# Optimization experiments

Measured on AMD Instinct MI355X. Metric: run time of the kernel, lower is better.

## Reference

```python
"""Two-layer hybrid bidirectional encoder trunk.

Layer 0 (even): RMSNorm -> one combined input projection partitioned among
  mixer A (short gated depthwise width-3 centred convolution, LFM2 style) and
  mixer B (chunked gMLP spatial gating unit, 128x128 position-mixing matrix per
  head group, full matrix since non-causal); each branch multiplied by its own
  SiLU gate path; branches concatenated -> one output projection -> residual.
Layer 1 (odd): RMSNorm -> one combined input projection partitioned among
  mixer C (RWKV-7 time mixing, forward and backward scans with separate
  token-shift / decay / in-context-rate parameters, summed) and mixer D
  (FNet-style real part of the 2-D DFT over (positions, group channels) followed
  by a per-group linear map); SiLU gates; concat -> output projection -> residual.
Final RMSNorm.

Input  x: (BATCH, SEQ, D_MODEL) float32
Output  : (BATCH, SEQ, D_MODEL)
"""
import jax, jax.numpy as jnp
from jax import lax

D_MODEL = 1024
BATCH = 2
SEQ = 8192
DEPTH = 2

N_EVEN = (DEPTH + 1) // 2
N_ODD = DEPTH // 2
RMS_EPS = 1e-6
A_WIDTH = D_MODEL
CONV_WIDTH = 3
B_WIDTH = D_MODEL
B_GROUPS = 8
CHUNK = 128
SGU_LN_EPS = 1e-5
C_WIDTH = D_MODEL
C_HEAD_DIM = 64
C_HEADS = C_WIDTH // C_HEAD_DIM
DECAY_LORA = 64
AAA_LORA = 64
GN_EPS = 64e-5
RWKV_STREAM = 3 * C_WIDTH + DECAY_LORA + AAA_LORA
RWKV_SPLITS = (C_WIDTH, 2 * C_WIDTH, 3 * C_WIDTH, 3 * C_WIDTH + DECAY_LORA)
D_WIDTH = D_MODEL // 2
D_GROUPS = 4
D_GROUP_DIM = D_WIDTH // D_GROUPS
EVEN_PROJ = 4 * A_WIDTH + 3 * B_WIDTH
EVEN_SPLITS = (A_WIDTH, 2 * A_WIDTH, 3 * A_WIDTH, 4 * A_WIDTH,
               4 * A_WIDTH + B_WIDTH, 4 * A_WIDTH + 2 * B_WIDTH)
ODD_PROJ = RWKV_STREAM + C_WIDTH + 2 * D_WIDTH
ODD_SPLITS = (RWKV_STREAM, RWKV_STREAM + C_WIDTH, RWKV_STREAM + C_WIDTH + D_WIDTH)


def rms_norm(x, g):
    xf = x.astype(jnp.float32)
    y = xf * lax.rsqrt(jnp.mean(xf * xf, axis=-1, keepdims=True) + RMS_EPS)
    return (y * g.astype(jnp.float32)).astype(x.dtype)


def layer_norm(x, g, b, eps):
    xf = x.astype(jnp.float32)
    mu = jnp.mean(xf, axis=-1, keepdims=True)
    var = jnp.mean(jnp.square(xf - mu), axis=-1, keepdims=True)
    y = (xf - mu) * lax.rsqrt(var + eps)
    return (y * g + b).astype(x.dtype)


def shift_prev(p):
    pad = [(0, 0)] * (p.ndim - 2) + [(1, 0), (0, 0)]
    return jnp.pad(p, pad)[..., :-1, :]


def shift_next(p):
    pad = [(0, 0)] * (p.ndim - 2) + [(0, 1), (0, 0)]
    return jnp.pad(p, pad)[..., 1:, :]


def short_conv_branch(h, gate_b, gate_c, conv_w):
    xc = gate_c * h
    y = conv_w[0] * shift_prev(xc) + conv_w[1] * xc + conv_w[2] * shift_next(xc)
    return gate_b * y


def chunked_sgu_branch(u, v, ln_g, ln_b, w_s, b_s):
    bsz, s, c = v.shape
    vn = layer_norm(v, ln_g, ln_b, SGU_LN_EPS)
    vc = vn.reshape(bsz, s // CHUNK, CHUNK, B_GROUPS, c // B_GROUPS)
    mixed = jnp.einsum('gij,bnjgd->bnigd', w_s, vc) + b_s.T[:, :, None]
    return u * mixed.reshape(bsz, s, c)


def wkv7_step(state, inp):
    r, w, k, v, a, b = inp
    sa = jnp.einsum('...ij,...j->...i', state, a)
    state = (state * w[..., None, :] + sa[..., :, None] * b[..., None, :]
             + v[..., :, None] * k[..., None, :])
    y = jnp.einsum('...ij,...j->...i', state, r)
    return state, y


def rwkv7_bidir_branch(p, mu, w0, w2, a0, a2, k_k, k_a, r_k, lnx_g, lnx_b):
    dtype = p.dtype
    bsz, s, _ = p.shape
    pf = p.astype(jnp.float32)
    shifted = jnp.stack([shift_prev(pf), shift_next(pf)])
    q = pf[None] + mu[:, None, None, :] * (shifted - pf[None])
    r, k, v, wd, ad = jnp.split(q, RWKV_SPLITS, axis=-1)
    z_w = w0[:, None, None, :] + jnp.einsum('dbsl,dlc->dbsc', jnp.tanh(wd), w2)
    decay = jnp.exp(-jnp.exp(-jax.nn.softplus(-z_w) - 0.5))
    a = jax.nn.sigmoid(a0[:, None, None, :] + jnp.einsum('dbsl,dlc->dbsc', ad, a2))
    heads = lambda t: t.reshape(t.shape[:3] + (C_HEADS, C_HEAD_DIM))
    kk = heads(k * k_k)
    kk = kk * lax.rsqrt(jnp.maximum(jnp.sum(kk * kk, axis=-1, keepdims=True), 1e-12))
    k = k * (1.0 + (a - 1.0) * k_a)
    r, k, v, decay, a = heads(r), heads(k), heads(v), heads(decay), heads(a)

    def to_scan(t):
        t = jnp.stack([t[0], jnp.flip(t[1], axis=1)])
        return jnp.moveaxis(t, 2, 0)

    init = jnp.zeros((2, bsz, C_HEADS, C_HEAD_DIM, C_HEAD_DIM), jnp.float32)
    xs = (to_scan(r), to_scan(decay), to_scan(k), to_scan(v), to_scan(-kk), to_scan(kk * a))
    _, y = lax.scan(wkv7_step, init, xs)
    y = jnp.moveaxis(y, 0, 2)
    y_sum = y[0] + jnp.flip(y[1], axis=1)
    out = layer_norm(y_sum, lnx_g.reshape(C_HEADS, C_HEAD_DIM),
                     lnx_b.reshape(C_HEADS, C_HEAD_DIM), GN_EPS)
    bonus = jnp.sum(r * k * r_k, axis=-1, keepdims=True) * v
    out = out + bonus[0] + bonus[1]
    return out.reshape(bsz, s, C_WIDTH).astype(dtype)


def fourier_branch(f, w_f):
    bsz, s, c = f.shape
    fg = f.reshape(bsz, s, D_GROUPS, D_GROUP_DIM).astype(jnp.float32)
    spec = jnp.fft.fft2(fg, axes=(1, 3), norm="ortho").real.astype(f.dtype)
    y = jnp.einsum('bsgd,gde->bsge', spec, w_f)
    return y.reshape(bsz, s, c)


def even_layer(h, w_in, conv_w, sgu_ln_g, sgu_ln_b, sgu_w, sgu_b, w_out):
    p = jnp.einsum('bsd,de->bse', h, w_in)
    xa, ba, ca, za, ub, vb, zb = jnp.split(p, EVEN_SPLITS, axis=-1)
    ya = short_conv_branch(xa, ba, ca, conv_w) * jax.nn.silu(za)
    yb = chunked_sgu_branch(ub, vb, sgu_ln_g, sgu_ln_b, sgu_w, sgu_b) * jax.nn.silu(zb)
    return jnp.einsum('bse,ed->bsd', jnp.concatenate([ya, yb], axis=-1), w_out)


def odd_layer(h, w_in, mu, w0, w2, a0, a2, k_k, k_a, r_k, lnx_g, lnx_b, fnet_w, w_out):
    p = jnp.einsum('bsd,de->bse', h, w_in)
    pc, zc, fd, zd = jnp.split(p, ODD_SPLITS, axis=-1)
    yc = rwkv7_bidir_branch(pc, mu, w0, w2, a0, a2, k_k, k_a, r_k, lnx_g, lnx_b) * jax.nn.silu(zc)
    yd = fourier_branch(fd, fnet_w) * jax.nn.silu(zd)
    return jnp.einsum('bse,ed->bsd', jnp.concatenate([yc, yd], axis=-1), w_out)


def setup_inputs(seed: int = 0) -> dict:
    key = jax.random.key(seed)
    ks = iter(jax.random.split(key, 32))
    nrm = lambda shape, scale: scale * jax.random.normal(next(ks), shape, jnp.float32)
    NE, NO = N_EVEN, N_ODD
    return {
        "x": nrm((BATCH, SEQ, D_MODEL), 1.0),
        "e_norm_g": 1.0 + nrm((NE, D_MODEL), 0.02),
        "e_w_in": nrm((NE, D_MODEL, EVEN_PROJ), D_MODEL ** -0.5),
        "e_conv_w": nrm((NE, CONV_WIDTH, A_WIDTH), CONV_WIDTH ** -0.5),
        "e_sgu_ln_g": 1.0 + nrm((NE, B_WIDTH), 0.02),
        "e_sgu_ln_b": nrm((NE, B_WIDTH), 0.02),
        "e_sgu_w": nrm((NE, B_GROUPS, CHUNK, CHUNK), CHUNK ** -0.5),
        "e_sgu_b": 1.0 + nrm((NE, B_GROUPS, CHUNK), 0.01),
        "e_w_out": nrm((NE, A_WIDTH + B_WIDTH, D_MODEL), (A_WIDTH + B_WIDTH) ** -0.5),
        "o_norm_g": 1.0 + nrm((NO, D_MODEL), 0.02),
        "o_w_in": nrm((NO, D_MODEL, ODD_PROJ), D_MODEL ** -0.5),
        "o_mu": jax.random.uniform(next(ks), (NO, 2, RWKV_STREAM), jnp.float32),
        "o_w0": nrm((NO, 2, C_WIDTH), 0.5),
        "o_w2": nrm((NO, 2, DECAY_LORA, C_WIDTH), 0.5 * DECAY_LORA ** -0.5),
        "o_a0": nrm((NO, 2, C_WIDTH), 0.1),
        "o_a2": nrm((NO, 2, AAA_LORA, C_WIDTH), 0.5 * AAA_LORA ** -0.5),
        "o_k_k": 0.85 + nrm((NO, C_WIDTH), 0.05),
        "o_k_a": 1.0 + nrm((NO, C_WIDTH), 0.05),
        "o_r_k": nrm((NO, C_HEADS, C_HEAD_DIM), 0.1),
        "o_lnx_g": 1.0 + nrm((NO, C_WIDTH), 0.02),
        "o_lnx_b": nrm((NO, C_WIDTH), 0.02),
        "o_fnet_w": nrm((NO, D_GROUPS, D_GROUP_DIM, D_GROUP_DIM), D_GROUP_DIM ** -0.5),
        "o_w_out": nrm((NO, C_WIDTH + D_WIDTH, D_MODEL), (C_WIDTH + D_WIDTH) ** -0.5),
        "final_norm_g": 1.0 + nrm((D_MODEL,), 0.02),
    }


def reference(x, e_norm_g, e_w_in, e_conv_w, e_sgu_ln_g, e_sgu_ln_b, e_sgu_w, e_sgu_b, e_w_out,
              o_norm_g, o_w_in, o_mu, o_w0, o_w2, o_a0, o_a2, o_k_k, o_k_a, o_r_k,
              o_lnx_g, o_lnx_b, o_fnet_w, o_w_out, final_norm_g):
    h = x
    for layer in range(DEPTH):
        i = layer // 2
        if layer % 2 == 0:
            h = h + even_layer(rms_norm(h, e_norm_g[i]), e_w_in[i], e_conv_w[i],
                               e_sgu_ln_g[i], e_sgu_ln_b[i], e_sgu_w[i], e_sgu_b[i], e_w_out[i])
        else:
            h = h + odd_layer(rms_norm(h, o_norm_g[i]), o_w_in[i], o_mu[i], o_w0[i], o_w2[i],
                              o_a0[i], o_a2[i], o_k_k[i], o_k_a[i], o_r_k[i],
                              o_lnx_g[i], o_lnx_b[i], o_fnet_w[i], o_w_out[i])
    return rms_norm(h, final_norm_g)
```

## Files before the change

kernel.hip:

```cpp
#include <hip/hip_runtime.h>
#include <hip/hip_cooperative_groups.h>
#include <cstdio>
#include <cstdint>
namespace cg = cooperative_groups;

#ifndef N_LAUNCH_MODE
#define N_LAUNCH_MODE 1
#endif

#ifndef REPMASK
#define REPMASK 0
#endif
#define LAS __attribute__((address_space(3)))
typedef _Float16 h16;
typedef _Float16 h16x8 __attribute__((ext_vector_type(8)));
typedef _Float16 h16x4 __attribute__((ext_vector_type(4)));
typedef float f32x2 __attribute__((ext_vector_type(2)));
typedef float f32x4 __attribute__((ext_vector_type(4)));
typedef float f32x16 __attribute__((ext_vector_type(16)));

constexpr int NTOK = 16384, DM = 1024, SEQ = 8192;
constexpr int LDS_MAIN = 131072;
constexpr int LDS_BYTES = LDS_MAIN + 16;
constexpr int NPHASE = 13;
// ... 167 lines not shown
        if (nloc == 0u) { xcd_barrier_complete(bar, b.x, nloc, nx); b.st[0] = nloc; b.st[1] = nx; }
        const unsigned old = xb_add(&bar[XB_XSUB(b.x)], 1u);
        const unsigned gen = old / nloc;
        if (old + 1u == (gen + 1u) * nloc) {
            __builtin_amdgcn_fence(__ATOMIC_RELEASE, "agent");
            asm volatile("s_waitcnt vmcnt(0)" ::: "memory");
            const unsigned og = xb_add(&bar[XB_TOP], 1u);
            const unsigned tg = og / nx;
            if (og + 1u == (tg + 1u) * nx) xb_add(&bar[XB_TOPGEN], 1u);
            else XB_SPIN(xb_ld(&bar[XB_TOPGEN]) == tg, bar);
            __builtin_amdgcn_fence(__ATOMIC_ACQUIRE, "agent");
            xb_add(&bar[XB_XGEN(b.x)], 1u);
            asm volatile("s_waitcnt vmcnt(0)" ::: "memory");
        } else {
            XB_SPIN(xb_ld(&bar[XB_XGEN(b.x)]) == gen, bar);
            __builtin_amdgcn_fence(__ATOMIC_ACQUIRE, "agent");
            asm volatile("s_waitcnt vmcnt(0)" ::: "memory");
        }
    }
    __syncthreads();
}

struct Params { const float* in[24]; float* out; unsigned char* ws; int ph_lo, ph_hi; };

__device__ __forceinline__ float silu_f(float x) { return x * __builtin_amdgcn_rcpf(1.f + __expf(-x)); }
__device__ __forceinline__ float sigmoid_f(float x) { return __builtin_amdgcn_rcpf(1.f + __expf(-x)); }
__device__ __forceinline__ float tanh_f(float x) { return 1.f - 2.f * __builtin_amdgcn_rcpf(__expf(2.f * x) + 1.f); }
__device__ __forceinline__ float wave_sum(float v) {
#pragma unroll
    for (int o = 1; o < 64; o <<= 1) v += __shfl_xor(v, o);
    return v;
}
template <int CTRL> __device__ __forceinline__ float dpp_f(float x) { return __int_as_float(__builtin_amdgcn_update_dpp(0, __float_as_int(x), CTRL, 0xf, 0xf, false)); }
__device__ __forceinline__ float red8(float x) {
    x += dpp_f<0xB1>(x); x += dpp_f<0x4E>(x); x += dpp_f<0x141>(x); return x;
}
__device__ __forceinline__ float red16(float x) {
    x += dpp_f<0xB1>(x); x += dpp_f<0x4E>(x); x += dpp_f<0x141>(x); x += dpp_f<0x140>(x); return x;
}

__device__ __forceinline__ int sigma1(int np) {
    const int T = np >> 8, c = np & 255;
    if (T < 16) { const int bj = c >> 7, wc = (c >> 5) & 3, n = (c >> 4) & 1, r = c & 15; return 1024 * (2 * bj + n) + 64 * T + 16 * wc + r; }
    if (T < 24) { return ((c >> 7) ? 6144 : 4096) + 128 * (T - 16) + (c & 127); }
    return 5120 + 256 * (T - 24) + c;
}

template <int MODE>
__device__ __forceinline__ void tr_item(const float* W, int K, int N, h16* WT, LAS float* scr, int item, int nblk, int lane) {
    const int kb = item / nblk, nb = item % nblk, k0 = 64 * kb, n0 = 32 * nb;
    const int np = n0 + (lane & 31);
    const int sc = (MODE == 1) ? sigma1(np) : np;
    const bool valid = (MODE != 2) || (np < 5248);
#pragma unroll 8
    for (int i = 0; i < 32; ++i) { const int kk = 2 * i + (lane >> 5); scr[kk * 33 + (lane & 31)] = valid ? W[(size_t)(k0 + kk) * N + sc] : 0.f; }
    asm volatile("s_waitcnt lgkmcnt(0)" ::: "memory");
    const int c = lane & 7;
#pragma unroll
    for (int j = 0; j < 4; ++j) { const int n = (lane >> 3) + 8 * j; const LAS float* s = scr + (8 * c) * 33 + n;
        h16x8 o;
#pragma unroll
        for (int e = 0; e < 8; ++e) o[e] = (h16)s[e * 33];
        *(h16x8*)(WT + (size_t)(n0 + n) * K + k0 + 8 * c) = o; }
    asm volatile("s_waitcnt lgkmcnt(0)" ::: "memory");
}

__device__ __forceinline__ void rms_row_f16(const float* xr, const h16* addr, const float* g, h16* orow, int lane) {
    f32x4 v[4]; float ss = 0.f;
#pragma unroll
    for (int j = 0; j < 4; ++j) { v[j] = *(const f32x4*)(xr + 4 * lane + 256 * j);
        if (addr) { const h16x4 a = *(const h16x4*)(addr + 4 * lane + 256 * j); v[j][0] += (float)a[0]; v[j][1] += (float)a[1]; v[j][2] += (float)a[2]; v[j][3] += (float)a[3]; }
        ss += v[j][0] * v[j][0] + v[j][1] * v[j][1] + v[j][2] * v[j][2] + v[j][3] * v[j][3]; }
    const float rs = rsqrtf(wave_sum(ss) * (1.f / 1024.f) + 1e-6f);
#pragma unroll
    for (int j = 0; j < 4; ++j) { const f32x4 gg = *(const f32x4*)(g + 4 * lane + 256 * j); h16x4 o;
        o[0] = (h16)(v[j][0] * rs * gg[0]); o[1] = (h16)(v[j][1] * rs * gg[1]); o[2] = (h16)(v[j][2] * rs * gg[2]); o[3] = (h16)(v[j][3] * rs * gg[3]);
        *(h16x4*)(orow + 4 * lane + 256 * j) = o; }
}

__device__ __forceinline__ void phase0(const Params& p, LAS unsigned char* lds) {
    const int tid = threadIdx.x, lane = tid & 63, wave = tid >> 6;
    const int gw = blockIdx.x * 8 + wave, NGW = gridDim.x * 8;
    LAS float* scr = (LAS float*)(lds + wave * 8448);
    h16* W1T = (h16*)(p.ws + WS_W1T); h16* W2T = (h16*)(p.ws + WS_W2T); h16* W3T = (h16*)(p.ws + WS_W3T); h16* W4T = (h16*)(p.ws + WS_W4T);
    constexpr int I1 = 16 * 224, I2 = 32 * 32, I3 = 16 * 168, I4 = 24 * 32;
    for (int it = gw; it < I1 + I2 + I3 + I4; it += NGW) {
        int r = it;
        if (r < I1) { tr_item<1>(p.in[2], 1024, 7168, W1T, scr, r, 224, lane); continue; } r -= I1;
        if (r < I2) { tr_item<0>(p.in[8], 2048, 1024, W2T, scr, r, 32, lane); continue; } r -= I2;
        if (r < I3) { tr_item<2>(p.in[10], 1024, 5248, W3T, scr, r, 168, lane); continue; } r -= I3;
        tr_item<0>(p.in[22], 1536, 1024, W4T, scr, r, 32, lane);
    }
    h16* H0 = (h16*)p.out;
    for (int r = gw; r < NTOK; r += NGW) rms_row_f16(p.in[0] + (size_t)r * DM, nullptr, p.in[1], H0 + (size_t)r * DM, lane);
    const int gt = blockIdx.x * 512 + tid, NGT = gridDim.x * 512;
    h16* WSH = (h16*)(p.ws + WS_WSH);
    for (int i = gt; i < 8 * 128 * 128; i += NGT) WSH[i] = (h16)p.in[6][i];
    { float* STZ = (float*)(p.ws + WS_STATS); for (int i = gt; i < 2 * NTOK; i += NGT) STZ[i] = 0.f; }
    h16* CWT = (h16*)(p.ws + WS_CWT);
    const float* wf = p.in[21];
    for (int i = gt; i < 4 * 128 * 256; i += NGT) {
        const int k = i & 255, e = (i >> 8) & 127, g = i >> 15, d = k & 127; const bool sn = k >= 128;
        float s = 0.f;
        for (int dp = 0; dp < 128; ++dp) { const float fr = (float)((d * dp) & 127) * (1.f / 128.f);
            const float tw = sn ? __builtin_amdgcn_sinf(fr) : __builtin_amdgcn_cosf(fr);
            s += tw * wf[(g * 128 + dp) * 128 + e]; }
        CWT[i] = (h16)(s * 0.08838834764831845f);
    }
}

struct Epi1 {
    static constexpr bool PERM = false;
    h16 *XC, *G, *U, *V; float* st;
    __device__ __forceinline__ void operator()(const f32x4 (&acc)[2][2][4][2], const pg8::Unit& u, int wr, int wc, int fr, int fq) const {
        const int T = u.pn; const int row0 = u.pm * 256 + wr * 64 + fr;
        if (T < 16) {
            const int ch = 64 * T + 16 * wc + 4 * fq;
#pragma unroll
            for (int ai = 0; ai < 2; ++ai)
#pragma unroll
                for (int m = 0; m < 4; ++m) { const size_t r = (size_t)(row0 + ai * 128 + m * 16);
                    const f32x4 xa = acc[ai][0][m][0], ba = acc[ai][0][m][1], ca = acc[ai][1][m][0], za = acc[ai][1][m][1];
                    h16x4 xc, gg;
#pragma unroll
                    for (int e = 0; e < 4; ++e) { xc[e] = (h16)(ca[e] * xa[e]); gg[e] = (h16)(ba[e] * silu_f(za[e])); }
                    *(h16x4*)(XC + r * 1024 + ch) = xc; *(h16x4*)(G + r * 1024 + ch) = gg; }
        } else if (T < 24) {
#pragma unroll
            for (int ai = 0; ai < 2; ++ai)
#pragma unroll
                for (int m = 0; m < 4; ++m) { const size_t r = (size_t)(row0 + ai * 128 + m * 16);
#pragma unroll
                    for (int n = 0; n < 2; ++n) { const int ch = 128 * (T - 16) + 32 * wc + 16 * n + 4 * fq;
                        const f32x4 ub = acc[ai][0][m][n], zb = acc[ai][1][m][n]; h16x4 o;
#pragma unroll
                        for (int e = 0; e < 4; ++e) o[e] = (h16)(ub[e] * silu_f(zb[e]));
                        *(h16x4*)(U + r * 1024 + ch) = o; } }
        } else {
#pragma unroll
            for (int ai = 0; ai < 2; ++ai)
#pragma unroll
                for (int m = 0; m < 4; ++m) { const size_t r = (size_t)(row0 + ai * 128 + m * 16); float s1 = 0.f, s2 = 0.f;
#pragma unroll
                    for (int bj = 0; bj < 2; ++bj)
#pragma unroll
                        for (int n = 0; n < 2; ++n) { const int ch = 256 * (T - 24) + 128 * bj + 32 * wc + 16 * n + 4 * fq;
                            const f32x4 v = acc[ai][bj][m][n]; h16x4 o;
// ... 33 lines not shown
            else if (c < 4224) { base = ZCD + (c - 3200); ld = 1536; }
            else if (c < 4736) { base = FD + (c - 4224); ld = 512; }
            else if (c < 5248) { base = ZCD + 1024 + (c - 4736); ld = 1536; }
            else continue;
#pragma unroll
            for (int ai = 0; ai < 2; ++ai)
#pragma unroll
                for (int m = 0; m < 4; ++m) { const size_t r = (size_t)(row0 + ai * 128 + m * 16); const f32x4 v0 = acc[ai][bj][m][0], v1 = acc[ai][bj][m][1]; h16x8 o;
#pragma unroll
                    for (int e = 0; e < 4; ++e) { o[e] = (h16)v0[e]; o[4 + e] = (h16)v1[e]; }
                    *(h16x8*)(base + r * ld) = o; } }
    }
};
struct Epi4 {
    static constexpr bool PERM = true;
    h16* O2;
    __device__ __forceinline__ void operator()(const f32x4 (&acc)[2][2][4][2], const pg8::Unit& u, int wr, int wc, int fr, int fq) const {
        const int row0 = u.pm * 256 + wr * 64 + fr, col0 = u.pn * 256 + wc * 32 + 8 * fq;
#pragma unroll
        for (int ai = 0; ai < 2; ++ai)
#pragma unroll
            for (int m = 0; m < 4; ++m) { const size_t r = (size_t)(row0 + ai * 128 + m * 16);
#pragma unroll
                for (int bj = 0; bj < 2; ++bj) { const f32x4 v0 = acc[ai][bj][m][0], v1 = acc[ai][bj][m][1]; h16x8 o;
#pragma unroll
                    for (int e = 0; e < 4; ++e) { o[e] = (h16)v0[e]; o[4 + e] = (h16)v1[e]; }
                    *(h16x8*)(O2 + r * 1024 + col0 + bj * 128) = o; } }
    }
};

__device__ __forceinline__ void phase_stats(const Params& p) {
    const int tid = threadIdx.x, lane = tid & 63, wave = tid >> 6;
    const int gw = blockIdx.x * 8 + wave, NGW = gridDim.x * 8;
    const h16* V = (const h16*)(p.ws + WS_V); float* ST = (float*)(p.ws + WS_STATS);
    for (int r = gw; r < NTOK; r += NGW) {
        const h16x8 a = *(const h16x8*)(V + (size_t)r * 1024 + 8 * lane), b = *(const h16x8*)(V + (size_t)r * 1024 + 512 + 8 * lane);
        float s = 0.f;
#pragma unroll
        for (int e = 0; e < 8; ++e) s += (float)a[e] + (float)b[e];
        const float mu = wave_sum(s) * (1.f / 1024.f); float q = 0.f;
#pragma unroll
        for (int e = 0; e < 8; ++e) { const float x = (float)a[e] - mu, y = (float)b[e] - mu; q += x * x + y * y; }
        const float rs = rsqrtf(wave_sum(q) * (1.f / 1024.f) + 1e-5f);
        if (lane == 0) { ST[2 * r] = mu; ST[2 * r + 1] = rs; }
    }
}

__device__ __forceinline__ void phase_mix0(const Params& p, LAS unsigned char* lds) {
    const int tid = threadIdx.x, lane = tid & 63, wave = tid >> 6;
    const h16* XC = (const h16*)(p.ws + WS_XC); const h16* G = (const h16*)(p.ws + WS_G); const h16* U = (const h16*)(p.ws + WS_U); const h16* V = (const h16*)(p.ws + WS_V);
    h16* YC = (h16*)(p.ws + WS_YCAT);
    const float* cw = p.in[3];
    const int gt = blockIdx.x * 512 + tid, NGT = gridDim.x * 512;
    for (int idx = gt; idx < NTOK * 128; idx += NGT) {
        const int t = idx >> 7, c8 = (idx & 127) * 8, tp = t & (SEQ - 1);
        const h16x8 zero = {0, 0, 0, 0, 0, 0, 0, 0};
        const h16x8 x0 = *(const h16x8*)(XC + (size_t)t * 1024 + c8);
        const h16x8 xm = tp > 0 ? *(const h16x8*)(XC + (size_t)(t - 1) * 1024 + c8) : zero;
        const h16x8 xp = tp < SEQ - 1 ? *(const h16x8*)(XC + (size_t)(t + 1) * 1024 + c8) : zero;
        const h16x8 gg = *(const h16x8*)(G + (size_t)t * 1024 + c8);
        h16x8 o;
#pragma unroll
        for (int e = 0; e < 8; ++e) { const float y = cw[c8 + e] * (float)xm[e] + cw[1024 + c8 + e] * (float)x0[e] + cw[2048 + c8 + e] * (float)xp[e]; o[e] = (h16)(y * (float)gg[e]); }
        *(h16x8*)(YC + (size_t)t * 2048 + c8) = o;
    }
    const float* ST = (const float*)(p.ws + WS_STATS); const h16* WSH = (const h16*)(p.ws + WS_WSH);
    const float* lng = p.in[4]; const float* lnb = p.in[5]; const float* bs = p.in[7];
    LAS h16* vnT = (LAS h16*)lds;
    for (int it = blockIdx.x; it < 1024; it += gridDim.x) {
        const int g = it & 7, bn = it >> 3, t0 = bn * 128;
        __syncthreads();
#pragma unroll
        for (int q = 0; q < 4; ++q) { const int pc = tid + 512 * q, j = pc >> 4, d8 = (pc & 15) * 8;
            const h16x8 v = *(const h16x8*)(V + (size_t)(t0 + j) * 1024 + g * 128 + d8);
            const float mu = ST[2 * (t0 + j)] * (1.f / 1024.f), rs = rsqrtf(fmaxf(ST[2 * (t0 + j) + 1] * (1.f / 1024.f) - mu * mu, 0.f) + 1e-5f);
#pragma unroll
            for (int e = 0; e < 8; ++e) vnT[(d8 + e) * 136 + j] = (h16)(((float)v[e] - mu) * rs * lng[g * 128 + d8 + e] + lnb[g * 128 + d8 + e]); }
        __syncthreads();
        const int itile = wave >> 1, dt0 = (wave & 1) * 2;
        f32x16 acc0, acc1;
#pragma unroll
        for (int e = 0; e < 16; ++e) { acc0[e] = 0.f; acc1[e] = 0.f; }
        const h16* Arow = WSH + ((size_t)g * 128 + itile * 32 + (lane & 31)) * 128 + 8 * (lane >> 5);
        const LAS h16* B0p = vnT + (dt0 * 32 + (lane & 31)) * 136 + 8 * (lane >> 5);
        const LAS h16* B1p = B0p + 32 * 136;
#pragma unroll
        for (int ks = 0; ks < 8; ++ks) {
            const h16x8 a = *(const h16x8*)(Arow + 16 * ks);
            const h16x8 b0 = *(const LAS h16x8*)(B0p + 16 * ks), b1 = *(const LAS h16x8*)(B1p + 16 * ks);
            acc0 = __builtin_amdgcn_mfma_f32_32x32x16_f16(a, b0, acc0, 0, 0, 0);
            acc1 = __builtin_amdgcn_mfma_f32_32x32x16_f16(a, b1, acc1, 0, 0, 0);
        }
#pragma unroll
        for (int r = 0; r < 16; ++r) { const int i = itile * 32 + (r & 3) + 8 * (r >> 2) + 4 * (lane >> 5); const size_t t = (size_t)(t0 + i);
            const float bias = bs[g * 128 + i];
            const int d0 = g * 128 + dt0 * 32 + (lane & 31);
            YC[t * 2048 + 1024 + d0] = (h16)((acc0[r] + bias) * (float)U[t * 1024 + d0]);
            YC[t * 2048 + 1024 + d0 + 32] = (h16)((acc1[r] + bias) * (float)U[t * 1024 + d0 + 32]); }
    }
}

__device__ __forceinline__ void phase_norm1(const Params& p) {
    const int tid = threadIdx.x, lane = tid & 63, wave = tid >> 6;
    const int gw = blockIdx.x * 8 + wave, NGW = gridDim.x * 8;
    const h16* O1 = (const h16*)(p.ws + WS_O1); h16* H1 = (h16*)p.out;
    for (int r = gw; r < NTOK; r += NGW) rms_row_f16(p.in[0] + (size_t)r * DM, O1 + (size_t)r * DM, p.in[9], H1 + (size_t)r * DM, lane);
}

__device__ __forceinline__ void phase_fft(const Params& p, LAS unsigned char* lds) {
    const int tid = threadIdx.x;
    const h16* FD = (const h16*)(p.ws + WS_FD);
    h16* SPr = (h16*)(p.ws + WS_SPR); h16* SPi = (h16*)(p.ws + WS_SPI);
    LAS f32x2* X0 = (LAS f32x2*)lds; LAS f32x2* X1 = X0 + 8192;
    for (int it = blockIdx.x; it < 256; it += gridDim.x) {
        const int b = it >> 7, c0 = 4 * (it & 127);
        __syncthreads();
        for (int t = tid; t < SEQ; t += 512) { const h16x4 v = *(const h16x4*)(FD + (size_t)(b * SEQ + t) * 512 + c0);
            X0[t] = (f32x2){(float)v[0], (float)v[1]}; X1[t] = (f32x2){(float)v[2], (float)v[3]}; }
        __syncthreads();
        for (int s = 0; s < 13; ++s) {
            const int half = 4096 >> s;
#pragma unroll 2
            for (int j = tid; j < 4096; j += 512) {
                const int pos = j & (half - 1), grp = j >> (12 - s), i0 = (grp << (13 - s)) + pos, i1 = i0 + half;
                const float fr = (float)(pos << s) * (1.f / 8192.f);
                const float c = __builtin_amdgcn_cosf(fr), sn = __builtin_amdgcn_sinf(fr);
                { const f32x2 a = X0[i0], bb = X0[i1]; const f32x2 d = a - bb; X0[i0] = a + bb; X0[i1] = (f32x2){d[0] * c + d[1] * sn, d[1] * c - d[0] * sn}; }
                { const f32x2 a = X1[i0], bb = X1[i1]; const f32x2 d = a - bb; X1[i0] = a + bb; X1[i1] = (f32x2){d[0] * c + d[1] * sn, d[1] * c - d[0] * sn}; }
            }
            __syncthreads();
        }
        const float sc = 0.5f * 0.011048543456039806f;
        for (int k = tid; k < SEQ; k += 512) {
            const int ra = __brev((unsigned)k) >> 19, rb = __brev((unsigned)((SEQ - k) & (SEQ - 1))) >> 19;
            const f32x2 za = X0[ra], zb = X0[rb], ya = X1[ra], yb = X1[rb];
            h16x4 orr, oi;
            orr[0] = (h16)((za[0] + zb[0]) * sc); oi[0] = (h16)((za[1] - zb[1]) * sc);
            orr[1] = (h16)((za[1] + zb[1]) * sc); oi[1] = (h16)((zb[0] - za[0]) * sc);
            orr[2] = (h16)((ya[0] + yb[0]) * sc); oi[2] = (h16)((ya[1] - yb[1]) * sc);
            orr[3] = (h16)((ya[1] + yb[1]) * sc); oi[3] = (h16)((yb[0] - ya[0]) * sc);
            *(h16x4*)(SPr + (size_t)(b * SEQ + k) * 512 + c0) = orr; *(h16x4*)(SPi + (size_t)(b * SEQ + k) * 512 + c0) = oi;
        }
    }
}

__device__ __forceinline__ void phase_fnet_out(const Params& p) {
    const int tid = threadIdx.x, lane = tid & 63, wave = tid >> 6;
    const int gw = blockIdx.x * 8 + wave, NGW = gridDim.x * 8;
    const h16* SPr = (const h16*)(p.ws + WS_SPR); const h16* SPi = (const h16*)(p.ws + WS_SPI);
    const h16* CWT = (const h16*)(p.ws + WS_CWT); h16* ZCD = (h16*)(p.ws + WS_ZCD);
    for (int w = gw; w < 8192; w += NGW) {
        const int et = w & 3, g = (w >> 2) & 3, tt = w >> 4;
        const size_t trow = (size_t)(tt * 32 + (lane & 31));
        const h16* Ar = SPr + trow * 512 + g * 128 + 8 * (lane >> 5); const h16* Ai = SPi + trow * 512 + g * 128 + 8 * (lane >> 5);
        const h16* Bp = CWT + ((size_t)(g * 128 + et * 32 + (lane & 31))) * 256 + 8 * (lane >> 5);
        f32x16 acc;
#pragma unroll
        for (int e = 0; e < 16; ++e) acc[e] = 0.f;
#pragma unroll
// ... 171 lines not shown
                    if (q == 0 && (lane & 7) == 0) SB[(size_t)(b * SEQ + t) * 16 + h] = sbn;
                }
                if (n >= 1) SCAN_YSTORE(n - 1);
            }
            LDS_BAR();
        }
        if (wave >= 4) SCAN_YSTORE(SEQ / 32 - 1);
#undef SCAN_LOAD
#undef SCAN_YSTORE
    }
}

__device__ __forceinline__ void phase_post(const Params& p) {
    const int tid = threadIdx.x;
    const h16* Y0 = (const h16*)p.out; const h16* Y1 = (const h16*)((const unsigned char*)p.out + 32 * MiB);
    const h16* PC = (const h16*)(p.ws + WS_PC); h16* ZCD = (h16*)(p.ws + WS_ZCD);
    const float* SB0 = (const float*)(p.ws + WS_SBON); const float* SB1 = SB0 + (size_t)NTOK * 16;
    const float* mu0 = p.in[11] + 2048; const float* mu1 = p.in[11] + 3200 + 2048;
    const float* lg = p.in[19]; const float* lb = p.in[20];
    const int gt = blockIdx.x * 512 + tid, NGT = gridDim.x * 512;
    for (int idx = gt; idx < NTOK * 128; idx += NGT) {
        const int t = idx >> 7, c = (idx & 127) * 8, hh = c >> 6, tp = t & (SEQ - 1);
        const h16x8 y0 = *(const h16x8*)(Y0 + (size_t)t * 1024 + c), y1 = *(const h16x8*)(Y1 + (size_t)t * 1024 + c);
        const h16x8 z8 = {0, 0, 0, 0, 0, 0, 0, 0};
        const h16x8 v0 = *(const h16x8*)(PC + (size_t)t * 3200 + 2048 + c);
        const h16x8 vm = tp > 0 ? *(const h16x8*)(PC + (size_t)(t - 1) * 3200 + 2048 + c) : z8;
        const h16x8 vp = tp < SEQ - 1 ? *(const h16x8*)(PC + (size_t)(t + 1) * 3200 + 2048 + c) : z8;
        const h16x8 zc = *(const h16x8*)(ZCD + (size_t)t * 1536 + c);
        const float s0 = SB0[(size_t)t * 16 + hh], s1 = SB1[(size_t)t * 16 + hh];
        float y[8], s = 0.f;
#pragma unroll
        for (int e = 0; e < 8; ++e) { y[e] = (float)y0[e] + (float)y1[e]; s += y[e]; }
        const float mean = red8(s) * (1.f / 64.f); float q = 0.f;
#pragma unroll
        for (int e = 0; e < 8; ++e) { y[e] -= mean; q += y[e] * y[e]; }
        const float rs = rsqrtf(red8(q) * (1.f / 64.f) + 64e-5f);
        const f32x4 lg0 = *(const f32x4*)(lg + c), lg1 = *(const f32x4*)(lg + c + 4), lb0 = *(const f32x4*)(lb + c), lb1 = *(const f32x4*)(lb + c + 4);
        const f32x4 ma0 = *(const f32x4*)(mu0 + c), ma1 = *(const f32x4*)(mu0 + c + 4), mb0 = *(const f32x4*)(mu1 + c), mb1 = *(const f32x4*)(mu1 + c + 4);
        h16x8 o;
#pragma unroll
        for (int e = 0; e < 8; ++e) { const float vv = (float)v0[e];
            const float m0 = e < 4 ? ma0[e & 3] : ma1[e & 3], m1 = e < 4 ? mb0[e & 3] : mb1[e & 3], gg = e < 4 ? lg0[e & 3] : lg1[e & 3], bb = e < 4 ? lb0[e & 3] : lb1[e & 3];
            const float vd0 = vv + m0 * ((float)vm[e] - vv), vd1 = vv + m1 * ((float)vp[e] - vv);
            const float val = y[e] * rs * gg + bb + s0 * vd0 + s1 * vd1;
            o[e] = (h16)(val * silu_f((float)zc[e])); }
        *(h16x8*)(ZCD + (size_t)t * 1536 + c) = o;
    }
}

__device__ __forceinline__ void phase_final(const Params& p) {
    const int tid = threadIdx.x, lane = tid & 63, wave = tid >> 6;
    const int gw = blockIdx.x * 8 + wave, NGW = gridDim.x * 8;
    const float* g = p.in[23]; const h16* O1 = (const h16*)(p.ws + WS_O1); const h16* O2 = (const h16*)(p.ws + WS_O2);
    for (int r = gw; r < NTOK; r += NGW) {
        const float* xr = p.in[0] + (size_t)r * DM; float* orow = p.out + (size_t)r * DM; f32x4 v[4]; float ss = 0.f;
#pragma unroll
        for (int j = 0; j < 4; ++j) { v[j] = *(const f32x4*)(xr + 4 * lane + 256 * j);
            const h16x4 a = *(const h16x4*)(O1 + (size_t)r * DM + 4 * lane + 256 * j), b = *(const h16x4*)(O2 + (size_t)r * DM + 4 * lane + 256 * j);
#pragma unroll
            for (int e = 0; e < 4; ++e) v[j][e] += (float)a[e] + (float)b[e];
            ss += v[j][0] * v[j][0] + v[j][1] * v[j][1] + v[j][2] * v[j][2] + v[j][3] * v[j][3]; }
        const float rs = rsqrtf(wave_sum(ss) * (1.f / 1024.f) + 1e-6f);
#pragma unroll
        for (int j = 0; j < 4; ++j) { const f32x4 gg = *(const f32x4*)(g + 4 * lane + 256 * j); f32x4 o = v[j] * rs; o = o * gg; *(f32x4*)(orow + 4 * lane + 256 * j) = o; }
    }
}

__global__ void __launch_bounds__(512, 2) mega(Params p) {
    extern __shared__ __attribute__((aligned(16))) unsigned char smem[];
    LAS unsigned char* lds = (LAS unsigned char*)smem;
    cg::grid_group grid = cg::this_grid();
    unsigned char* ws = p.ws;
    const int lo = p.ph_lo, hi = p.ph_hi;
#define IN(k) (lo <= (k) && (k) < hi)
    volatile LAS unsigned* bst = (volatile LAS unsigned*)(lds + LDS_MAIN);
    if (threadIdx.x < 4) bst[threadIdx.x] = 0u;
    __syncthreads();
    const XcdBarrier bar = xcd_barrier_post((unsigned*)(ws + WS_BAR), bst);
    if (hi > 1000) grid.sync();
#define SEAM(k) do { if (IN(k) && IN((k) + 1)) { xcd_barrier(bar); if ((REPMASK >> 13) & 1) xcd_barrier(bar); } } while (0)
    if (IN(0)) for (int rep_ = 0; rep_ <= ((REPMASK >> 0) & 1); ++rep_) { phase0(p, lds); } SEAM(0);
    if (IN(1)) for (int rep_ = 0; rep_ <= ((REPMASK >> 1) & 1); ++rep_) { pg8::Gemm g{(const h16*)p.out, (const h16*)(ws + WS_W1T), NTOK, 7168, 1024}; pg8::StaticOrder S; S.init(NTOK, 7168, gridDim.x, blockIdx.x);
                 Epi1 E{(h16*)(ws + WS_XC), (h16*)(ws + WS_G), (h16*)(ws + WS_U), (h16*)(ws + WS_V), (float*)(ws + WS_STATS)}; pg8::gemm_phase<Epi1>(lds, g, S, E); } SEAM(1);
    if (IN(3)) for (int rep_ = 0; rep_ <= ((REPMASK >> 3) & 1); ++rep_) { phase_mix0(p, lds); } SEAM(3);
    if (IN(4)) for (int rep_ = 0; rep_ <= ((REPMASK >> 4) & 1); ++rep_) { pg8::Gemm g{(const h16*)(ws + WS_YCAT), (const h16*)(ws + WS_W2T), NTOK, 1024, 2048}; pg8::StaticOrder S; S.init(NTOK, 1024, gridDim.x, blockIdx.x);
                 Epi2 E{(h16*)(ws + WS_O1)}; pg8::gemm_phase<Epi2>(lds, g, S, E); } SEAM(4);
    if (IN(5)) for (int rep_ = 0; rep_ <= ((REPMASK >> 5) & 1); ++rep_) { phase_norm1(p); } SEAM(5);
    if (IN(6)) for (int rep_ = 0; rep_ <= ((REPMASK >> 6) & 1); ++rep_) { pg8::Gemm g{(const h16*)p.out, (const h16*)(ws + WS_W3T), NTOK, 5376, 1024}; pg8::StaticOrder S; S.init(NTOK, 5376, gridDim.x, blockIdx.x);
                 Epi3 E{(h16*)(ws + WS_PC), (h16*)(ws + WS_ZCD), (h16*)(ws + WS_FD)}; pg8::gemm_phase<Epi3>(lds, g, S, E); } SEAM(6);
    if (IN(7)) for (int rep_ = 0; rep_ <= ((REPMASK >> 7) & 1); ++rep_) { phase_fft(p, lds); }
    if (IN(8)) for (int rep_ = 0; rep_ <= ((REPMASK >> 8) & 1); ++rep_) { phase_scan(p, lds); } SEAM(8);
    if (IN(9)) for (int rep_ = 0; rep_ <= ((REPMASK >> 9) & 1); ++rep_) { phase_fnet_out(p); }
    if (IN(10)) for (int rep_ = 0; rep_ <= ((REPMASK >> 10) & 1); ++rep_) { phase_post(p); } SEAM(10);
    if (IN(11)) for (int rep_ = 0; rep_ <= ((REPMASK >> 11) & 1); ++rep_) { pg8::Gemm g{(const h16*)(ws + WS_ZCD), (const h16*)(ws + WS_W4T), NTOK, 1024, 1536}; pg8::StaticOrder S; S.init(NTOK, 1024, gridDim.x, blockIdx.x);
                  Epi4 E{(h16*)(ws + WS_O2)}; pg8::gemm_phase<Epi4>(lds, g, S, E); } SEAM(11);
    if (IN(12)) for (int rep_ = 0; rep_ <= ((REPMASK >> 12) & 1); ++rep_) { phase_final(p); }
}

extern "C" void kernel_launch(void* const* d_in, const int* in_sizes, int n_in, void* d_out, int out_size, void* d_ws, size_t ws_size, hipStream_t stream) {
    static int grid = 0;
    if (grid == 0) {
        int dev = 0, cus = 0, per_cu = 0;
        hipGetDevice(&dev);
        hipDeviceGetAttribute(&cus, hipDeviceAttributeMultiprocessorCount, dev);
        if (hipFuncSetAttribute((const void*)mega, hipFuncAttributeMaxDynamicSharedMemorySize, LDS_BYTES) != hipSuccess) fprintf(stderr, "kernel_launch: hipFuncSetAttribute failed\n");
        hipOccupancyMaxActiveBlocksPerMultiprocessor(&per_cu, (const void*)mega, 512, LDS_BYTES);
        if (per_cu < 1) { fprintf(stderr, "kernel_launch: occupancy query says %d blocks per CU\n", per_cu); per_cu = 1; }
        (void)hipGetLastError();
        grid = cus;
        if (grid < 64) grid = 64;
    }
    if (hipMemsetAsync((unsigned char*)d_ws + WS_BAR, 0, XCD_BAR_WORDS * 4, stream) != hipSuccess) fprintf(stderr, "kernel_launch: memset of the barrier words failed\n");
    Params p{};
    for (int i = 0; i < 24; ++i) p.in[i] = (const float*)d_in[i];
    p.out = (float*)d_out; p.ws = (unsigned char*)d_ws;
#if N_LAUNCH_MODE == 1
    p.ph_lo = 0; p.ph_hi = NPHASE;
// ... 8 lines not shown
```

Measured before the change: 1.756 ms.

## Batch loads across two rows/items in memory-bound phases and swizzle SGU LDS tile

Several memory-bound phases (weight transpose, RMSNorm rows, depthwise conv, final norm) now issue all global loads for two rows or items before computing, to raise memory-level parallelism per wave. The RMSNorm and final-norm paths process two rows per wave with interleaved shuffle reductions. The SGU phase uses an XOR swizzle on the transposed LDS tile to reduce bank conflicts on MFMA B-operand reads. The cost is higher register pressure, and the duplicate-row fallback at the tail redundantly recomputes one row.

```diff
diff --git a/kernel.hip b/kernel.hip
--- a/kernel.hip
+++ b/kernel.hip
@@ -243,8 +243,11 @@
     const int np = n0 + (lane & 31);
     const int sc = (MODE == 1) ? sigma1(np) : np;
     const bool valid = (MODE != 2) || (np < 5248);
-#pragma unroll 8
-    for (int i = 0; i < 32; ++i) { const int kk = 2 * i + (lane >> 5); scr[kk * 33 + (lane & 31)] = valid ? W[(size_t)(k0 + kk) * N + sc] : 0.f; }
+    float wv_[32];
+#pragma unroll
+    for (int i = 0; i < 32; ++i) { const int kk = 2 * i + (lane >> 5); wv_[i] = valid ? W[(size_t)(k0 + kk) * N + sc] : 0.f; }
+#pragma unroll
+    for (int i = 0; i < 32; ++i) { const int kk = 2 * i + (lane >> 5); scr[kk * 33 + (lane & 31)] = wv_[i]; }
     asm volatile("s_waitcnt lgkmcnt(0)" ::: "memory");
     const int c = lane & 7;
 #pragma unroll
@@ -256,17 +259,25 @@
     asm volatile("s_waitcnt lgkmcnt(0)" ::: "memory");
 }
 
-__device__ __forceinline__ void rms_row_f16(const float* xr, const h16* addr, const float* g, h16* orow, int lane) {
-    f32x4 v[4]; float ss = 0.f;
-#pragma unroll
-    for (int j = 0; j < 4; ++j) { v[j] = *(const f32x4*)(xr + 4 * lane + 256 * j);
-        if (addr) { const h16x4 a = *(const h16x4*)(addr + 4 * lane + 256 * j); v[j][0] += (float)a[0]; v[j][1] += (float)a[1]; v[j][2] += (float)a[2]; v[j][3] += (float)a[3]; }
-        ss += v[j][0] * v[j][0] + v[j][1] * v[j][1] + v[j][2] * v[j][2] + v[j][3] * v[j][3]; }
-    const float rs = rsqrtf(wave_sum(ss) * (1.f / 1024.f) + 1e-6f);
-#pragma unroll
-    for (int j = 0; j < 4; ++j) { const f32x4 gg = *(const f32x4*)(g + 4 * lane + 256 * j); h16x4 o;
-        o[0] = (h16)(v[j][0] * rs * gg[0]); o[1] = (h16)(v[j][1] * rs * gg[1]); o[2] = (h16)(v[j][2] * rs * gg[2]); o[3] = (h16)(v[j][3] * rs * gg[3]);
-        *(h16x4*)(orow + 4 * lane + 256 * j) = o; }
+__device__ __forceinline__ void rms_rows2_f16(const float* x0, const float* x1, const h16* ad0, const h16* ad1, const float* g, h16* or0, h16* or1, int lane) {
+    f32x4 v[2][4]; h16x4 a[2][4]; float ss[2] = {0.f, 0.f};
+#pragma unroll
+    for (int j = 0; j < 4; ++j) { v[0][j] = *(const f32x4*)(x0 + 4 * lane + 256 * j); v[1][j] = *(const f32x4*)(x1 + 4 * lane + 256 * j);
+        if (ad0) { a[0][j] = *(const h16x4*)(ad0 + 4 * lane + 256 * j); a[1][j] = *(const h16x4*)(ad1 + 4 * lane + 256 * j); } }
+#pragma unroll
+    for (int u = 0; u < 2; ++u)
+#pragma unroll
+        for (int j = 0; j < 4; ++j) {
+            if (ad0) { v[u][j][0] += (float)a[u][j][0]; v[u][j][1] += (float)a[u][j][1]; v[u][j][2] += (float)a[u][j][2]; v[u][j][3] += (float)a[u][j][3]; }
+            ss[u] += v[u][j][0] * v[u][j][0] + v[u][j][1] * v[u][j][1] + v[u][j][2] * v[u][j][2] + v[u][j][3] * v[u][j][3]; }
+#pragma unroll
+    for (int o = 1; o < 64; o <<= 1) { ss[0] += __shfl_xor(ss[0], o); ss[1] += __shfl_xor(ss[1], o); }
+    const float rs0 = rsqrtf(ss[0] * (1.f / 1024.f) + 1e-6f), rs1 = rsqrtf(ss[1] * (1.f / 1024.f) + 1e-6f);
+#pragma unroll
+    for (int j = 0; j < 4; ++j) { const f32x4 gg = *(const f32x4*)(g + 4 * lane + 256 * j); h16x4 o0, o1;
+#pragma unroll
+        for (int e = 0; e < 4; ++e) { o0[e] = (h16)(v[0][j][e] * rs0 * gg[e]); o1[e] = (h16)(v[1][j][e] * rs1 * gg[e]); }
+        *(h16x4*)(or0 + 4 * lane + 256 * j) = o0; *(h16x4*)(or1 + 4 * lane + 256 * j) = o1; }
 }
 
 __device__ __forceinline__ void phase0(const Params& p, LAS unsigned char* lds) {
@@ -283,7 +294,8 @@
         tr_item<0>(p.in[22], 1536, 1024, W4T, scr, r, 32, lane);
     }
     h16* H0 = (h16*)p.out;
-    for (int r = gw; r < NTOK; r += NGW) rms_row_f16(p.in[0] + (size_t)r * DM, nullptr, p.in[1], H0 + (size_t)r * DM, lane);
+    for (int r = gw; r < NTOK; r += 2 * NGW) { const int r1 = (r + NGW < NTOK) ? r + NGW : r;
+        rms_rows2_f16(p.in[0] + (size_t)r * DM, p.in[0] + (size_t)r1 * DM, nullptr, nullptr, p.in[1], H0 + (size_t)r * DM, H0 + (size_t)r1 * DM, lane); }
     const int gt = blockIdx.x * 512 + tid, NGT = gridDim.x * 512;
     h16* WSH = (h16*)(p.ws + WS_WSH);
     for (int i = gt; i < 8 * 128 * 128; i += NGT) WSH[i] = (h16)p.in[6][i];
@@ -423,17 +435,20 @@
     h16* YC = (h16*)(p.ws + WS_YCAT);
     const float* cw = p.in[3];
     const int gt = blockIdx.x * 512 + tid, NGT = gridDim.x * 512;
-    for (int idx = gt; idx < NTOK * 128; idx += NGT) {
-        const int t = idx >> 7, c8 = (idx & 127) * 8, tp = t & (SEQ - 1);
+    for (int idx0 = gt; idx0 < NTOK * 128; idx0 += 2 * NGT) {
+        h16x8 x0[2], xm[2], xp[2], gg[2]; int tt[2], cc[2];
         const h16x8 zero = {0, 0, 0, 0, 0, 0, 0, 0};
-        const h16x8 x0 = *(const h16x8*)(XC + (size_t)t * 1024 + c8);
-        const h16x8 xm = tp > 0 ? *(const h16x8*)(XC + (size_t)(t - 1) * 1024 + c8) : zero;
-        const h16x8 xp = tp < SEQ - 1 ? *(const h16x8*)(XC + (size_t)(t + 1) * 1024 + c8) : zero;
-        const h16x8 gg = *(const h16x8*)(G + (size_t)t * 1024 + c8);
-        h16x8 o;
-#pragma unroll
-        for (int e = 0; e < 8; ++e) { const float y = cw[c8 + e] * (float)xm[e] + cw[1024 + c8 + e] * (float)x0[e] + cw[2048 + c8 + e] * (float)xp[e]; o[e] = (h16)(y * (float)gg[e]); }
-        *(h16x8*)(YC + (size_t)t * 2048 + c8) = o;
+#pragma unroll
+        for (int u = 0; u < 2; ++u) { const int idx = (idx0 + u * NGT < NTOK * 128) ? idx0 + u * NGT : idx0; const int t = idx >> 7, c8 = (idx & 127) * 8, tp = t & (SEQ - 1); tt[u] = t; cc[u] = c8;
+            x0[u] = *(const h16x8*)(XC + (size_t)t * 1024 + c8);
+            xm[u] = tp > 0 ? *(const h16x8*)(XC + (size_t)(t - 1) * 1024 + c8) : zero;
+            xp[u] = tp < SEQ - 1 ? *(const h16x8*)(XC + (size_t)(t + 1) * 1024 + c8) : zero;
+            gg[u] = *(const h16x8*)(G + (size_t)t * 1024 + c8); }
+#pragma unroll
+        for (int u = 0; u < 2; ++u) { const int c8 = cc[u]; h16x8 o;
+#pragma unroll
+            for (int e = 0; e < 8; ++e) { const float y = cw[c8 + e] * (float)xm[u][e] + cw[1024 + c8 + e] * (float)x0[u][e] + cw[2048 + c8 + e] * (float)xp[u][e]; o[e] = (h16)(y * (float)gg[u][e]); }
+            *(h16x8*)(YC + (size_t)tt[u] * 2048 + c8) = o; }
     }
     const float* ST = (const float*)(p.ws + WS_STATS); const h16* WSH = (const h16*)(p.ws + WS_WSH);
     const float* lng = p.in[4]; const float* lnb = p.in[5]; const float* bs = p.in[7];
@@ -446,19 +461,20 @@
             const h16x8 v = *(const h16x8*)(V + (size_t)(t0 + j) * 1024 + g * 128 + d8);
             const float mu = ST[2 * (t0 + j)] * (1.f / 1024.f), rs = rsqrtf(fmaxf(ST[2 * (t0 + j) + 1] * (1.f / 1024.f) - mu * mu, 0.f) + 1e-5f);
 #pragma unroll
-            for (int e = 0; e < 8; ++e) vnT[(d8 + e) * 136 + j] = (h16)(((float)v[e] - mu) * rs * lng[g * 128 + d8 + e] + lnb[g * 128 + d8 + e]); }
+            for (int e = 0; e < 8; ++e) vnT[(d8 + e) * 136 + ((((j >> 3) ^ (pc & 15)) << 3) | (j & 7))] = (h16)(((float)v[e] - mu) * rs * lng[g * 128 + d8 + e] + lnb[g * 128 + d8 + e]); }
         __syncthreads();
         const int itile = wave >> 1, dt0 = (wave & 1) * 2;
         f32x16 acc0, acc1;
 #pragma unroll
         for (int e = 0; e < 16; ++e) { acc0[e] = 0.f; acc1[e] = 0.f; }
         const h16* Arow = WSH + ((size_t)g * 128 + itile * 32 + (lane & 31)) * 128 + 8 * (lane >> 5);
-        const LAS h16* B0p = vnT + (dt0 * 32 + (lane & 31)) * 136 + 8 * (lane >> 5);
-        const LAS h16* B1p = B0p + 32 * 136;
+        const int d0_ = dt0 * 32 + (lane & 31), d1_ = d0_ + 32;
+        const LAS h16* B0p = vnT + d0_ * 136; const LAS h16* B1p = vnT + d1_ * 136;
 #pragma unroll
         for (int ks = 0; ks < 8; ++ks) {
             const h16x8 a = *(const h16x8*)(Arow + 16 * ks);
-            const h16x8 b0 = *(const LAS h16x8*)(B0p + 16 * ks), b1 = *(const LAS h16x8*)(B1p + 16 * ks);
+            const int jg = 2 * ks + (lane >> 5);
+            const h16x8 b0 = *(const LAS h16x8*)(B0p + ((jg ^ ((d0_ >> 3) & 15)) << 3)), b1 = *(const LAS h16x8*)(B1p + ((jg ^ ((d1_ >> 3) & 15)) << 3));
             acc0 = __builtin_amdgcn_mfma_f32_32x32x16_f16(a, b0, acc0, 0, 0, 0);
             acc1 = __builtin_amdgcn_mfma_f32_32x32x16_f16(a, b1, acc1, 0, 0, 0);
         }
@@ -475,7 +491,8 @@
     const int tid = threadIdx.x, lane = tid & 63, wave = tid >> 6;
     const int gw = blockIdx.x * 8 + wave, NGW = gridDim.x * 8;
     const h16* O1 = (const h16*)(p.ws + WS_O1); h16* H1 = (h16*)p.out;
-    for (int r = gw; r < NTOK; r += NGW) rms_row_f16(p.in[0] + (size_t)r * DM, O1 + (size_t)r * DM, p.in[9], H1 + (size_t)r * DM, lane);
+    for (int r = gw; r < NTOK; r += 2 * NGW) { const int r1 = (r + NGW < NTOK) ? r + NGW : r;
+        rms_rows2_f16(p.in[0] + (size_t)r * DM, p.in[0] + (size_t)r1 * DM, O1 + (size_t)r * DM, O1 + (size_t)r1 * DM, p.in[9], H1 + (size_t)r * DM, H1 + (size_t)r1 * DM, lane); }
 }
 
 __device__ __forceinline__ void phase_fft(const Params& p, LAS unsigned char* lds) {
@@ -753,17 +770,27 @@
     const int tid = threadIdx.x, lane = tid & 63, wave = tid >> 6;
     const int gw = blockIdx.x * 8 + wave, NGW = gridDim.x * 8;
     const float* g = p.in[23]; const h16* O1 = (const h16*)(p.ws + WS_O1); const h16* O2 = (const h16*)(p.ws + WS_O2);
-    for (int r = gw; r < NTOK; r += NGW) {
-        const float* xr = p.in[0] + (size_t)r * DM; float* orow = p.out + (size_t)r * DM; f32x4 v[4]; float ss = 0.f;
-#pragma unroll
-        for (int j = 0; j < 4; ++j) { v[j] = *(const f32x4*)(xr + 4 * lane + 256 * j);
-            const h16x4 a = *(const h16x4*)(O1 + (size_t)r * DM + 4 * lane + 256 * j), b = *(const h16x4*)(O2 + (size_t)r * DM + 4 * lane + 256 * j);
-#pragma unroll
-            for (int e = 0; e < 4; ++e) v[j][e] += (float)a[e] + (float)b[e];
-            ss += v[j][0] * v[j][0] + v[j][1] * v[j][1] + v[j][2] * v[j][2] + v[j][3] * v[j][3]; }
-        const float rs = rsqrtf(wave_sum(ss) * (1.f / 1024.f) + 1e-6f);
-#pragma unroll
-        for (int j = 0; j < 4; ++j) { const f32x4 gg = *(const f32x4*)(g + 4 * lane + 256 * j); f32x4 o = v[j] * rs; o = o * gg; *(f32x4*)(orow + 4 * lane + 256 * j) = o; }
+    for (int r = gw; r < NTOK; r += 2 * NGW) {
+        const int rr[2] = {r, (r + NGW < NTOK) ? r + NGW : r};
+        f32x4 v[2][4]; h16x4 a[2][4], b[2][4]; float ss[2] = {0.f, 0.f};
+#pragma unroll
+        for (int u = 0; u < 2; ++u)
+#pragma unroll
+            for (int j = 0; j < 4; ++j) { const size_t o = (size_t)rr[u] * DM + 4 * lane + 256 * j; v[u][j] = *(const f32x4*)(p.in[0] + o); a[u][j] = *(const h16x4*)(O1 + o); b[u][j] = *(const h16x4*)(O2 + o); }
+#pragma unroll
+        for (int u = 0; u < 2; ++u)
+#pragma unroll
+            for (int j = 0; j < 4; ++j) {
+#pragma unroll
+                for (int e = 0; e < 4; ++e) v[u][j][e] += (float)a[u][j][e] + (float)b[u][j][e];
+                ss[u] += v[u][j][0] * v[u][j][0] + v[u][j][1] * v[u][j][1] + v[u][j][2] * v[u][j][2] + v[u][j][3] * v[u][j][3]; }
+#pragma unroll
+        for (int o = 1; o < 64; o <<= 1) { ss[0] += __shfl_xor(ss[0], o); ss[1] += __shfl_xor(ss[1], o); }
+        const float rs[2] = {rsqrtf(ss[0] * (1.f / 1024.f) + 1e-6f), rsqrtf(ss[1] * (1.f / 1024.f) + 1e-6f)};
+#pragma unroll
+        for (int j = 0; j < 4; ++j) { const f32x4 gg = *(const f32x4*)(g + 4 * lane + 256 * j);
+#pragma unroll
+            for (int u = 0; u < 2; ++u) { f32x4 o = v[u][j] * rs[u]; o = o * gg; *(f32x4*)(p.out + (size_t)rr[u] * DM + 4 * lane + 256 * j) = o; } }
     }
 }
 
```

After: 1.742 ms. No clear change (-0.8%).
